# Kernel optimization log

Hardware: AMD Instinct MI355X
Metric: run time of the kernel (lower is better)

## Reference

```python
"""One inference step (DEPTH trunk layers) of a hybrid diffusion / flow-matching backbone.

Each layer: adaLN-modulated RMSNorm -> ONE combined input projection whose columns feed two
parallel head groups (16 heads of 2-D neighbourhood attention with learned relative-position
bias, and 4 FNet channel groups taking the real part of a 2-D DFT over (positions, channels)),
then concat -> ONE output projection, gated residual; then adaLN-modulated RMSNorm -> dense
SwiGLU FFN, gated residual. One final RMSNorm. Context tokens form an un-noised prefix
processed by the same weights, modulated by c_ctx, reading only context; latent tokens attend
in one softmax to their grid neighbourhood plus all context keys.

Inputs:
  x_prompt (BATCH, SEQ, D_MODEL)             context tokens of new requests (group i)
  x_sample (DEC_BATCH, DEC_SEQ, D_MODEL)     full noisy latent grid of other requests (group ii)
  cache_k  (DEC_BATCH, DEPTH, PAST_LEN, N_HEADS, HEAD_DIM)  cached context keys
  cache_v  (DEC_BATCH, DEPTH, PAST_LEN, N_HEADS, HEAD_DIM)  cached context values
  c        (DEC_BATCH, D_MODEL)              conditioning vectors of group ii
  c_ctx    (D_MODEL,)                        learned modulation vector for context tokens
  per-layer weights with leading DEPTH dim, final_g (D_MODEL,)
Returns the tuple (y_prompt, y_sample, new_cache_k, new_cache_v):
  y_prompt    (BATCH, SEQ, D_MODEL)
  y_sample    (DEC_BATCH, DEC_SEQ, D_MODEL)
  new_cache_k (BATCH, DEPTH, SEQ, N_HEADS, HEAD_DIM)
  new_cache_v (BATCH, DEPTH, SEQ, N_HEADS, HEAD_DIM)
"""
import jax
import jax.numpy as jnp
from jax import lax
import numpy as np

D_MODEL = 4096
BATCH = 32
SEQ = 256
DEPTH = 1
DEC_BATCH = 4
DEC_SEQ = 2048
PAST_LEN = 256

GRID_W = 64
D_ATT = D_MODEL // 2
D_FOURIER = D_MODEL - D_ATT
D_MIX = D_ATT + D_FOURIER
HEAD_DIM = 128
N_HEADS = D_ATT // HEAD_DIM
N_FGROUPS = 4
FGROUP_DIM = D_FOURIER // N_FGROUPS
WIN_H = 8
WIN_W = 16
D_FF = ((8 * D_MODEL + 3 * 256 - 1) // (3 * 256)) * 256
Q_BLOCK = 128
EPS = 1e-6
NEG_INF = -1e30


def rmsnorm(x, g):
    xf = x.astype(jnp.float32)
    y = xf * lax.rsqrt(jnp.mean(xf * xf, axis=-1, keepdims=True) + EPS)
    return (y * g.astype(jnp.float32)).astype(x.dtype)


def ada_mod(cvec, w_ada, b_ada):
    m = jax.nn.silu(cvec) @ w_ada + b_ada
    return jnp.split(m[:, None, :], 6, axis=-1)


def modulate(h, shift, scale):
    return h * (1 + scale) + shift


def swiglu(h, w_gate, w_up, w_down):
    return (jax.nn.silu(h @ w_gate) * (h @ w_up)) @ w_down


def mixer_split(h, w_in):
    b, t, _ = h.shape
    proj = h @ w_in
    q, k, v, u = jnp.split(proj, [D_ATT, 2 * D_ATT, 3 * D_ATT], axis=-1)
    return (q.reshape(b, t, N_HEADS, HEAD_DIM), k.reshape(b, t, N_HEADS, HEAD_DIM),
            v.reshape(b, t, N_HEADS, HEAD_DIM), u)


def fourier_mix(u):
    b, t, _ = u.shape
    ug = u.reshape(b, t, N_FGROUPS, FGROUP_DIM).astype(jnp.float32)
    f = jnp.fft.fft2(ug, axes=(1, 3), norm="ortho").real
    return f.reshape(b, t, D_FOURIER).astype(u.dtype)


def _dense_attend(q, k, v):
    s = jnp.einsum("bqhd,bkhd->bhqk", q, k).astype(jnp.float32) * (HEAD_DIM ** -0.5)
    p = jax.nn.softmax(s, axis=-1).astype(v.dtype)
    return jnp.einsum("bhqk,bkhd->bqhd", p, v)


def context_attention(q, k, v):
    b, s, h, d = q.shape
    qb = q.reshape(b, s // Q_BLOCK, Q_BLOCK, h, d).transpose(1, 0, 2, 3, 4)
    o = lax.map(lambda qi: _dense_attend(qi, k, v), qb)
    return o.transpose(1, 0, 2, 3, 4).reshape(b, s, h * d)


def neighbourhood_attention(q, k, v, k_ctx, v_ctx, rpb):
    b, t, h, d = q.shape
    rows = t // GRID_W
    win_h = min(WIN_H, rows)
    n_loc = win_h * GRID_W
    col = np.arange(GRID_W)
    cstart = np.clip(col - WIN_W // 2, 0, GRID_W - WIN_W)
    col_mask = (col[None, :] >= cstart[:, None]) & (col[None, :] < cstart[:, None] + WIN_W)
    dc_idx = jnp.asarray(np.clip(col[None, :] - col[:, None] + WIN_W - 1, 0, 2 * WIN_W - 2))
    mask = jnp.asarray(np.tile(col_mask, (1, win_h)))
    r = np.arange(rows)
    rstart = np.clip(r - WIN_H // 2, 0, rows - win_h)
    key_rows = rstart[:, None] + np.arange(win_h)[None, :]
    dr_idx = key_rows - r[:, None] + WIN_H - 1
    qg = q.reshape(b, rows, GRID_W, h, d).transpose(1, 0, 2, 3, 4)
    kg = k.reshape(b, rows, GRID_W, h, d)
    vg = v.reshape(b, rows, GRID_W, h, d)
    scale = d ** -0.5

    def row_block(args):
        q_r, rows_r, dr_r = args
        k_win = jnp.take(kg, rows_r, axis=1).reshape(b, n_loc, h, d)
        v_win = jnp.take(vg, rows_r, axis=1).reshape(b, n_loc, h, d)
        bias = rpb[:, dr_r[:, None, None], dc_idx[None, :, :]]
        bias = bias.transpose(0, 2, 1, 3).reshape(h, GRID_W, n_loc).astype(jnp.float32)
        s_loc = jnp.einsum("bqhd,bkhd->bhqk", q_r, k_win).astype(jnp.float32) * scale + bias
        s_loc = jnp.where(mask, s_loc, NEG_INF)
        s_ctx = jnp.einsum("bqhd,bkhd->bhqk", q_r, k_ctx).astype(jnp.float32) * scale
        p = jax.nn.softmax(jnp.concatenate([s_loc, s_ctx], axis=-1), axis=-1).astype(v.dtype)
        return (jnp.einsum("bhqk,bkhd->bqhd", p[..., :n_loc], v_win)
                + jnp.einsum("bhqk,bkhd->bqhd", p[..., n_loc:], v_ctx))

    o = lax.map(row_block, (qg, jnp.asarray(key_rows), jnp.asarray(dr_idx)))
    return o.transpose(1, 0, 2, 3, 4).reshape(b, t, h * d)


def setup_inputs(seed: int = 0) -> dict:
    key = jax.random.key(seed)
    ks = jax.random.split(key, 17)
    f32 = jnp.float32

    def nrm(k, shape, s=1.0):
        return jax.random.normal(k, shape, f32) * s

    return {
        "x_prompt": nrm(ks[0], (BATCH, SEQ, D_MODEL)),
        "x_sample": nrm(ks[1], (DEC_BATCH, DEC_SEQ, D_MODEL)),
        "cache_k": nrm(ks[2], (DEC_BATCH, DEPTH, PAST_LEN, N_HEADS, HEAD_DIM)),
        "cache_v": nrm(ks[3], (DEC_BATCH, DEPTH, PAST_LEN, N_HEADS, HEAD_DIM)),
        "c": nrm(ks[4], (DEC_BATCH, D_MODEL)),
        "c_ctx": nrm(ks[5], (D_MODEL,)),
        "w_ada": nrm(ks[6], (DEPTH, D_MODEL, 6 * D_MODEL), 0.5 * D_MODEL ** -0.5),
        "b_ada": nrm(ks[7], (DEPTH, 6 * D_MODEL), 0.01),
        "norm1_g": 1.0 + nrm(ks[8], (DEPTH, D_MODEL), 0.02),
        "w_in": nrm(ks[9], (DEPTH, D_MODEL, 3 * D_ATT + D_FOURIER), D_MODEL ** -0.5),
        "rpb": nrm(ks[10], (DEPTH, N_HEADS, 2 * WIN_H - 1, 2 * WIN_W - 1), 0.1),
        "w_out": nrm(ks[11], (DEPTH, D_MIX, D_MODEL), D_MIX ** -0.5),
        "norm2_g": 1.0 + nrm(ks[12], (DEPTH, D_MODEL), 0.02),
        "w_gate": nrm(ks[13], (DEPTH, D_MODEL, D_FF), D_MODEL ** -0.5),
        "w_up": nrm(ks[14], (DEPTH, D_MODEL, D_FF), D_MODEL ** -0.5),
        "w_down": nrm(ks[15], (DEPTH, D_FF, D_MODEL), D_FF ** -0.5),
        "final_g": 1.0 + nrm(ks[16], (D_MODEL,), 0.02),
    }


def reference(x_prompt, x_sample, cache_k, cache_v, c, c_ctx, w_ada, b_ada, norm1_g, w_in,
              rpb, w_out, norm2_g, w_gate, w_up, w_down, final_g):
    xp = x_prompt
    xs = x_sample
    new_k = []
    new_v = []
    for l in range(DEPTH):
        sh1, sc1, g1, sh2, sc2, g2 = ada_mod(c_ctx[None, :], w_ada[l], b_ada[l])
        h = modulate(rmsnorm(xp, norm1_g[l]), sh1, sc1)
        q, k, v, u = mixer_split(h, w_in[l])
        mix = jnp.concatenate([context_attention(q, k, v), fourier_mix(u)], axis=-1)
        xp = xp + g1 * (mix @ w_out[l])
        h = modulate(rmsnorm(xp, norm2_g[l]), sh2, sc2)
        xp = xp + g2 * swiglu(h, w_gate[l], w_up[l], w_down[l])
        new_k.append(k)
        new_v.append(v)
        sh1, sc1, g1, sh2, sc2, g2 = ada_mod(c, w_ada[l], b_ada[l])
        h = modulate(rmsnorm(xs, norm1_g[l]), sh1, sc1)
        q, k, v, u = mixer_split(h, w_in[l])
        att = neighbourhood_attention(q, k, v, cache_k[:, l], cache_v[:, l], rpb[l])
        mix = jnp.concatenate([att, fourier_mix(u)], axis=-1)
        xs = xs + g1 * (mix @ w_out[l])
        h = modulate(rmsnorm(xs, norm2_g[l]), sh2, sc2)
        xs = xs + g2 * swiglu(h, w_gate[l], w_up[l], w_down[l])
    y_prompt = rmsnorm(xp, final_g)
    y_sample = rmsnorm(xs, final_g)
    new_cache_k = jnp.stack(new_k, axis=1)
    new_cache_v = jnp.stack(new_v, axis=1)
    return (y_prompt, y_sample, new_cache_k, new_cache_v)
```

## Files before the change

kernel.hip:

```cpp
#include <hip/hip_runtime.h>
#include <hip/hip_bf16.h>
#include <cstdio>
#include <cstdint>

#ifndef MK_N_LAUNCHES
#define MK_N_LAUNCHES 1
#endif

constexpr int DM = 4096, NTOK = 16384, NPROMPT = 8192, DATT = 2048, DFF = 11008, NH = 16, HD = 128;
constexpr int NMODV = 5, MODW = 6 * DM;
constexpr int KSPLIT = 16, KSPLIT2 = 32, MODC1 = 8192;
constexpr float EPS = 1e-6f;

constexpr size_t MiB = 1u << 20;
constexpr size_t WS_CTL = 0, CTL_ZERO_BYTES = 1 * MiB;
constexpr size_t WS_MODP = 1 * MiB;
constexpr size_t WS_MOD = 9 * MiB;
constexpr size_t WS_WIN = 10 * MiB;
constexpr size_t WS_WOUT = WS_WIN + 64 * MiB;
constexpr size_t WS_WGU = WS_WOUT + 32 * MiB;
constexpr size_t WS_WD = WS_WGU + 172 * MiB;
constexpr size_t WS_CK = WS_WD + 86 * MiB;
constexpr size_t WS_CV = WS_CK + 4 * MiB;
constexpr size_t WS_DT256 = WS_CV + 4 * MiB;
// ... 135 lines not shown
struct EpiF2x {
    static constexpr bool PERM = true; bf16_t* MIX;
    __device__ __forceinline__ void operator()(const f32x4 (&acc)[2][2][4][2], const Unit& u, int wr, int wc, int fr, int fq) const {
        const int mir = u.pn >> 1, c0 = (u.pn & 1) * 256;
#pragma unroll
        for (int ai = 0; ai < 2; ++ai) { const int R0 = u.pm * 256 + ai * HALF; int T, tok0, kt0;
            if (R0 < 4096) { T = 256; tok0 = (R0 >> 7) * 256; kt0 = 0; } else { const int Rp = R0 - 4096; T = 2048; tok0 = NPROMPT + (Rp >> 10) * 2048; kt0 = Rp & 1023; }
            const int tok = tok0 + (mir ? T - kt0 : kt0);
            store_half_bf16(acc[ai], MIX + (size_t)tok * DM + DATT + u.z * 512 + c0, mir ? -(long)DM : (long)DM, kt0 == 0 ? 0 : -1, wr, wc, fr, fq); }
    }
};
struct EpiDelta {
    static constexpr bool PERM = true;
    bf16_t* Dl; const float* gate;
    __device__ __forceinline__ void operator()(const f32x4 (&acc)[2][2][4][2], const Unit& u, int wr, int wc, int fr, int fq) const {
        const int bidx = u.pm < 32 ? 0 : 1 + ((u.pm - 32) >> 3);
        const int col0 = u.pn * 256 + wc * 32 + 8 * fq;
        const float* gp = gate + (size_t)bidx * MODW + col0;
        f32x4 gv[2][2];
#pragma unroll
        for (int bj = 0; bj < 2; ++bj)
#pragma unroll
            for (int n = 0; n < 2; ++n) gv[bj][n] = *(const f32x4*)(gp + bj * HALF + 4 * n);
        bf16_t* p0 = Dl + (size_t)(u.pm * 256 + wr * 64 + fr) * DM + col0;
#pragma unroll
        for (int ai = 0; ai < 2; ++ai)
#pragma unroll
            for (int m = 0; m < 4; ++m) { bf16_t* rowp = p0 + (size_t)(ai * HALF + m * 16) * DM;
#pragma unroll
                for (int bj = 0; bj < 2; ++bj) { const f32x4 v0 = acc[ai][bj][m][0] * gv[bj][0], v1 = acc[ai][bj][m][1] * gv[bj][1];
                    u32x4 w; w.x = cvt_pk_bf16(v0[0], v0[1]); w.y = cvt_pk_bf16(v0[2], v0[3]); w.z = cvt_pk_bf16(v1[0], v1[1]); w.w = cvt_pk_bf16(v1[2], v1[3]);
                    *(u32x4*)(rowp + bj * HALF) = w; } }
    }
};
struct EpiSwiglu {
    static constexpr bool PERM = true; bf16_t* ACT;
    static __device__ __forceinline__ float sw(float g, float u) { return g * __builtin_amdgcn_rcpf(1.0f + __builtin_amdgcn_exp2f(-1.4426950408889634f * g)) * u; }
    __device__ __forceinline__ void operator()(const f32x4 (&acc)[2][2][4][2], const Unit& u, int wr, int wc, int fr, int fq) const {
        bf16_t* p0 = ACT + ((size_t)(u.pm * (DFF / 64) + u.pn * 2 + (wc >> 1)) * 256 + wr * 64 + fr) * 64 + (wc & 1) * 32 + 8 * fq;
#pragma unroll
        for (int ai = 0; ai < 2; ++ai)
#pragma unroll
            for (int m = 0; m < 4; ++m) { const f32x4 g0 = acc[ai][0][m][0], g1 = acc[ai][0][m][1], u0 = acc[ai][1][m][0], u1 = acc[ai][1][m][1];
                u32x4 w; w.x = cvt_pk_bf16(sw(g0[0], u0[0]), sw(g0[1], u0[1])); w.y = cvt_pk_bf16(sw(g0[2], u0[2]), sw(g0[3], u0[3]));
                w.z = cvt_pk_bf16(sw(g1[0], u1[0]), sw(g1[1], u1[1])); w.w = cvt_pk_bf16(sw(g1[2], u1[2]), sw(g1[3], u1[3]));
                __builtin_nontemporal_store(w, (u32x4*)(p0 + (size_t)(ai * HALF + m * 16) * 64)); }
    }
};

__device__ __forceinline__ void wht8(float (&a)[8]) {
#pragma unroll
    for (int st = 1; st < 8; st <<= 1)
#pragma unroll
        for (int i = 0; i < 8; ++i) if (!(i & st)) { const float x = a[i], y = a[i | st]; a[i] = x + y; a[i | st] = x - y; }
#pragma unroll
    for (int i = 0; i < 8; ++i) a[i] *= 0.35355339059327373f;
}
struct EpiKV8 {
    static constexpr bool PERM = true; bf16_t* QKV; const float* sA; const float* sW;
    __device__ __forceinline__ void operator()(const f32x4 (&acc)[2][2][4][2], const Unit& u, int wr, int wc, int fr, int fq) const {
        typedef int v4i_ __attribute__((ext_vector_type(4)));
        const int t = u.pn >> 3, colt = (u.pn & 7) * 256, row0 = u.pm * 256 + wr * 64 + fr, col0 = colt + wc * 32 + 8 * fq;
        const float* swp = sW + (size_t)(u.pn - 8) * 256 + wc * 32 + 8 * fq;
        f32x4 sc[2][2];
#pragma unroll
        for (int bj = 0; bj < 2; ++bj)
#pragma unroll
            for (int n = 0; n < 2; ++n) sc[bj][n] = *(const f32x4*)(swp + bj * HALF + 4 * n);
        bf16_t* p0 = QKV + (size_t)t * NTOK * DATT + (size_t)row0 * DATT + col0;
#pragma unroll
        for (int ai = 0; ai < 2; ++ai)
#pragma unroll
            for (int m = 0; m < 4; ++m) { bf16_t* rowp = p0 + (size_t)(ai * HALF + m * 16) * DATT; const float sr = sA[row0 + ai * HALF + m * 16];
#pragma unroll
                for (int bj = 0; bj < 2; ++bj) { const v4i_ i0 = __builtin_bit_cast(v4i_, acc[ai][bj][m][0]), i1 = __builtin_bit_cast(v4i_, acc[ai][bj][m][1]); f32x4 v0, v1;
#pragma unroll
                    for (int e = 0; e < 4; ++e) { v0[e] = (float)i0[e] * (sr * sc[bj][0][e]); v1[e] = (float)i1[e] * (sr * sc[bj][1][e]); }
                    u32x4 w; w.x = cvt_pk_bf16(v0[0], v0[1]); w.y = cvt_pk_bf16(v0[2], v0[3]); w.z = cvt_pk_bf16(v1[0], v1[1]); w.w = cvt_pk_bf16(v1[2], v1[3]);
                    *(u32x4*)(rowp + bj * HALF) = w; } }
    }
};
struct EpiQ8 {
    static constexpr bool PERM = true; bf16_t* Q; const float* sA; const float* sW;
    __device__ __forceinline__ void operator()(const f32x4 (&acc)[2][2][4][2], const Unit& u, int wr, int wc, int fr, int fq) const {
        typedef int v4i_ __attribute__((ext_vector_type(4)));
        const int row0 = u.pm * 256 + wr * 64 + fr, col0 = u.pn * 256 + wc * 32 + 8 * fq;
        f32x4 sc[2][2];
#pragma unroll
        for (int bj = 0; bj < 2; ++bj)
#pragma unroll
            for (int n = 0; n < 2; ++n) sc[bj][n] = *(const f32x4*)(sW + col0 + bj * HALF + 4 * n);
        bf16_t* p0 = Q + (size_t)row0 * DATT + col0;
#pragma unroll
        for (int ai = 0; ai < 2; ++ai)
#pragma unroll
            for (int m = 0; m < 4; ++m) { bf16_t* rowp = p0 + (size_t)(ai * HALF + m * 16) * DATT; const float sr = sA[row0 + ai * HALF + m * 16];
#pragma unroll
                for (int bj = 0; bj < 2; ++bj) { const v4i_ i0 = __builtin_bit_cast(v4i_, acc[ai][bj][m][0]), i1 = __builtin_bit_cast(v4i_, acc[ai][bj][m][1]); f32x4 v0, v1;
#pragma unroll
                    for (int e = 0; e < 4; ++e) { v0[e] = (float)i0[e] * (sr * sc[bj][0][e]); v1[e] = (float)i1[e] * (sr * sc[bj][1][e]); }
                    u32x4 w; w.x = cvt_pk_bf16(v0[0], v0[1]); w.y = cvt_pk_bf16(v0[2], v0[3]); w.z = cvt_pk_bf16(v1[0], v1[1]); w.w = cvt_pk_bf16(v1[2], v1[3]);
                    *(u32x4*)(rowp + bj * HALF) = w; } }
    }
};
struct EpiUT8 {
    static constexpr bool PERM = true; bf16_t* UT; const float* sRow; const float* sCol;
    __device__ __forceinline__ void operator()(const f32x4 (&acc)[2][2][4][2], const Unit& u, int wr, int wc, int fr, int fq) const {
        typedef int v4i_ __attribute__((ext_vector_type(4)));
        const int row0 = u.pm * 256 + wr * 64 + fr, col0 = u.pn * 256 + wc * 32 + 8 * fq;
        f32x4 sc[2][2];
#pragma unroll
        for (int bj = 0; bj < 2; ++bj)
#pragma unroll
            for (int n = 0; n < 2; ++n) sc[bj][n] = *(const f32x4*)(sCol + col0 + bj * HALF + 4 * n);
        bf16_t* p0 = UT + (size_t)row0 * NTOK + col0;
#pragma unroll
        for (int ai = 0; ai < 2; ++ai)
#pragma unroll
            for (int m = 0; m < 4; ++m) { bf16_t* rowp = p0 + (size_t)(ai * HALF + m * 16) * NTOK; const float sr = sRow[row0 + ai * HALF + m * 16];
#pragma unroll
                for (int bj = 0; bj < 2; ++bj) { const v4i_ i0 = __builtin_bit_cast(v4i_, acc[ai][bj][m][0]), i1 = __builtin_bit_cast(v4i_, acc[ai][bj][m][1]); f32x4 v0, v1;
#pragma unroll
                    for (int e = 0; e < 4; ++e) { v0[e] = (float)i0[e] * (sr * sc[bj][0][e]); v1[e] = (float)i1[e] * (sr * sc[bj][1][e]); }
                    u32x4 w; w.x = cvt_pk_bf16(v0[0], v0[1]); w.y = cvt_pk_bf16(v0[2], v0[3]); w.z = cvt_pk_bf16(v1[0], v1[1]); w.w = cvt_pk_bf16(v1[2], v1[3]);
                    *(u32x4*)(rowp + bj * HALF) = w; } }
    }
};
struct EpiDelta8 {
    static constexpr bool PERM = true; bf16_t* Dl; const float* gate; const float* sA; const float* sW;
    __device__ __forceinline__ void operator()(const f32x4 (&acc)[2][2][4][2], const Unit& u, int wr, int wc, int fr, int fq) const {
        typedef int v4i_ __attribute__((ext_vector_type(4)));
        const int bidx = u.pm < 32 ? 0 : 1 + ((u.pm - 32) >> 3);
        const int col0 = u.pn * 256 + wc * 32 + 8 * fq;
        const float* gp = gate + (size_t)bidx * MODW + col0; const float* swp = sW + col0;
        f32x4 gv[2][2];
#pragma unroll
        for (int bj = 0; bj < 2; ++bj)
#pragma unroll
            for (int n = 0; n < 2; ++n) gv[bj][n] = *(const f32x4*)(gp + bj * HALF + 4 * n) * *(const f32x4*)(swp + bj * HALF + 4 * n);
        bf16_t* p0 = Dl + (size_t)(u.pm * 256 + wr * 64 + fr) * DM + col0; const float* sap = sA + (size_t)u.pm * 256 + wr * 64 + fr;
#pragma unroll
        for (int ai = 0; ai < 2; ++ai)
#pragma unroll
            for (int m = 0; m < 4; ++m) { bf16_t* rowp = p0 + (size_t)(ai * HALF + m * 16) * DM; const float sa = sap[ai * HALF + m * 16];
#pragma unroll
                for (int bj = 0; bj < 2; ++bj) { const v4i_ i0 = __builtin_bit_cast(v4i_, acc[ai][bj][m][0]), i1 = __builtin_bit_cast(v4i_, acc[ai][bj][m][1]); f32x4 v0, v1;
#pragma unroll
                    for (int e = 0; e < 4; ++e) { v0[e] = (float)i0[e] * (sa * gv[bj][0][e]); v1[e] = (float)i1[e] * (sa * gv[bj][1][e]); }
                    u32x4 w; w.x = cvt_pk_bf16(v0[0], v0[1]); w.y = cvt_pk_bf16(v0[2], v0[3]); w.z = cvt_pk_bf16(v1[0], v1[1]); w.w = cvt_pk_bf16(v1[2], v1[3]);
                    *(u32x4*)(rowp + bj * HALF) = w; } }
    }
};
struct EpiSwiglu8 {
    static constexpr bool PERM = true; bf16_t* ACT; const float* sA; const float* sW; unsigned* rowmax;
    __device__ __forceinline__ void operator()(const f32x4 (&acc)[2][2][4][2], const Unit& u, int wr, int wc, int fr, int fq) const {
        typedef int v4i_ __attribute__((ext_vector_type(4)));
        bf16_t* p0 = ACT + ((size_t)(u.pm * (DFF / 64) + u.pn * 2 + (wc >> 1)) * 256 + wr * 64 + fr) * 64 + (wc & 1) * 32 + 8 * fq;
        const float* swp = sW + (size_t)u.pn * 256 + wc * 32 + 8 * fq;
        const f32x4 sg0 = *(const f32x4*)swp, sg1 = *(const f32x4*)(swp + 4), su0 = *(const f32x4*)(swp + HALF), su1 = *(const f32x4*)(swp + HALF + 4);
        const int row0 = u.pm * 256 + wr * 64 + fr; const float* sap = sA + row0;
#pragma unroll
        for (int ai = 0; ai < 2; ++ai)
#pragma unroll
            for (int m = 0; m < 4; ++m) { const float sa = sap[ai * HALF + m * 16];
                const v4i_ ig0 = __builtin_bit_cast(v4i_, acc[ai][0][m][0]), ig1 = __builtin_bit_cast(v4i_, acc[ai][0][m][1]), iu0 = __builtin_bit_cast(v4i_, acc[ai][1][m][0]), iu1 = __builtin_bit_cast(v4i_, acc[ai][1][m][1]);
                float a[8];
#pragma unroll
                for (int e = 0; e < 4; ++e) { a[e] = EpiSwiglu::sw((float)ig0[e] * (sa * sg0[e]), (float)iu0[e] * (sa * su0[e])); a[4 + e] = EpiSwiglu::sw((float)ig1[e] * (sa * sg1[e]), (float)iu1[e] * (sa * su1[e])); }
                wht8(a);
                u32x4 w; w.x = cvt_pk_bf16(a[0], a[1]); w.y = cvt_pk_bf16(a[2], a[3]); w.z = cvt_pk_bf16(a[4], a[5]); w.w = cvt_pk_bf16(a[6], a[7]);
                *(u32x4*)(p0 + (size_t)(ai * HALF + m * 16) * 64) = w;
                float mx = fmaxf(fmaxf(fmaxf(fabsf(a[0]), fabsf(a[1])), fmaxf(fabsf(a[2]), fabsf(a[3]))), fmaxf(fmaxf(fabsf(a[4]), fabsf(a[5])), fmaxf(fabsf(a[6]), fabsf(a[7]))));
                mx = fmaxf(mx, __shfl_xor(mx, 16)); mx = fmaxf(mx, __shfl_xor(mx, 32));
                if (fq == 0) __hip_atomic_fetch_max(rowmax + row0 + ai * HALF + m * 16, cvt_pk_bf16(mx, mx) << 16, __ATOMIC_RELAXED, __HIP_MEMORY_SCOPE_AGENT); }
    }
};

template <class Epi, class Sched, bool ALIGN_EPI, bool I8 = false>
__device__ __forceinline__ void gemm_phase(PG8_LAS unsigned char* lds, const Gemm g, const Sched& S, const Epi& E) {
    const int tid = threadIdx.x, wid = __builtin_amdgcn_readfirstlane(tid >> 6), lane = tid & 63, wr = wid >> 2, wc = wid & 3, fr = lane & 15, fq = lane >> 4;
    const int K = g.K, nt = K / BK;
    unsigned voffA[2], voffB[2];
#pragma unroll
    for (int i = 0; i < 2; ++i) { int R, C; stage_rc(tid * 16 + i * 8192, R, C); const int Rb = Epi::PERM ? ((R & ~31) + perm32(R & 31)) : R;
        voffA[i] = (unsigned)(R * g.lda + C) * 2u; voffB[i] = (unsigned)(Rb * g.ldb + C) * 2u; }
    const size_t kstepA = g.kstepA, kstepB = g.kstepB, hstepA = g.hstepA, hstepB = g.hstepB;
    const unsigned ldsw = (unsigned)wid * 1024u;
    const int aoff = lds_byte(wr * 64 + fr, fq * 8), boff = lds_byte(wc * 32 + fr, fq * 8);
#define PG8_SA(b, h) (((b) * 2 + (h)) * HTB)
#define PG8_SB(b, h) ((4 + (b) * 2 + (h)) * HTB)
#define PG8_STAGE(bufoff, gbase, voff) do { _Pragma("unroll") for (int _i = 0; _i < 2; ++_i) \
        __builtin_amdgcn_global_load_lds((const unsigned*)((const char*)(gbase) + (voff)[_i]), (PG8_LAS unsigned*)(lds + (bufoff) + ldsw + _i * 8192), 16, 0, 0); } while (0)
#define PG8_STAGEB(bufoff, gbase, voff) do { _Pragma("unroll") for (int _i = 0; _i < 2; ++_i) \
        __builtin_amdgcn_global_load_lds((const unsigned*)((const char*)(gbase) + (voff)[_i]), (PG8_LAS unsigned*)(lds + (bufoff) + ldsw + _i * 8192), 16, 0, 0); } while (0)
#define PG8_LDA(dst, b, h) do { _Pragma("unroll") for (int m = 0; m < 4; ++m) _Pragma("unroll") for (int k = 0; k < 2; ++k) dst[m][k] = *(const PG8_LAS bf16x8*)(lds + PG8_SA(b, h) + aoff + m * 2048 + k * 1024); } while (0)
#define PG8_LDB(dst, b, h) do { _Pragma("unroll") for (int n = 0; n < 2; ++n) _Pragma("unroll") for (int k = 0; k < 2; ++k) dst[n][k] = *(const PG8_LAS bf16x8*)(lds + PG8_SB(b, h) + boff + n * 2048 + k * 1024); } while (0)
#define PG8_MMA(ai, bj, At, Bt) do { __builtin_amdgcn_s_setprio(1); _Pragma("unroll") for (int m = 0; m < 4; ++m) _Pragma("unroll") for (int n = 0; n < 2; ++n) _Pragma("unroll") for (int k = 0; k < 2; ++k) { \
        if constexpr (I8) { typedef int v4i_ __attribute__((ext_vector_type(4))); \
            acc[ai][bj][m][n] = __builtin_bit_cast(f32x4, __builtin_amdgcn_mfma_i32_16x16x64_i8(__builtin_bit_cast(v4i_, Bt[n][k]), __builtin_bit_cast(v4i_, At[m][k]), __builtin_bit_cast(v4i_, acc[ai][bj][m][n]), 0, 0, 0)); } \
        else acc[ai][bj][m][n] = __builtin_amdgcn_mfma_f32_16x16x32_bf16(Bt[n][k], At[m][k], acc[ai][bj][m][n], 0, 0, 0); } __builtin_amdgcn_s_setprio(0); } while (0)
#define PG8_WAIT_V(n) asm volatile("s_waitcnt vmcnt(" #n ")" ::: "memory")
#define PG8_WAIT_L(n) asm volatile("s_waitcnt lgkmcnt(" #n ")" ::: "memory")
#define PG8_BAR __builtin_amdgcn_s_barrier()
#define PG8_SCHED __builtin_amdgcn_sched_barrier(0)
    Unit cur, nxt; int ui = 0;
    if (!S.next(0, cur)) return;
    f32x4 acc[2][2][4][2];
#pragma unroll
    for (int a = 0; a < 2; ++a)
#pragma unroll
        for (int b = 0; b < 2; ++b)
#pragma unroll
            for (int m = 0; m < 4; ++m)
#pragma unroll
                for (int n = 0; n < 2; ++n) acc[a][b][m][n] = (f32x4){0.f, 0.f, 0.f, 0.f};
    bf16x8 At[4][2], B0[2][2], B1[2][2];
    const char* cA = cur.a; const char* cB = cur.b;
    PG8_STAGEB(PG8_SB(0, 0), cB, voffB); PG8_STAGEB(PG8_SB(0, 1), cB + hstepB, voffB); PG8_STAGE(PG8_SA(0, 0), cA, voffA); PG8_STAGE(PG8_SA(0, 1), cA + hstepA, voffA);
    if (wr == 1) PG8_BAR;
    PG8_WAIT_V(2); PG8_BAR;
    PG8_STAGEB(PG8_SB(1, 0), cB + kstepB, voffB); PG8_STAGE(PG8_SA(1, 0), cA + kstepA, voffA); PG8_STAGEB(PG8_SB(1, 1), cB + hstepB + kstepB, voffB);
    PG8_WAIT_V(6); PG8_BAR;
    for (;;) {
        const bool has_next = S.next(ui + 1, nxt);
        const char* nA = has_next ? nxt.a : cA; const char* nB = has_next ? nxt.b : cB;
        for (int t = 0; t < nt; t += 2) {
            const bool last = (t == nt - 2);
            const char* a1 = cA + (size_t)(t + 1) * kstepA;
            const char* a2 = last ? nA : cA + (size_t)(t + 2) * kstepA; const char* b2 = last ? nB : cB + (size_t)(t + 2) * kstepB;
            const char* a3 = a2 + kstepA; const char* b3 = b2 + kstepB;
            PG8_LDB(B0, 0, 0); PG8_LDB(B1, 0, 1); PG8_SCHED; PG8_LDA(At, 0, 0); PG8_STAGE(PG8_SA(1, 1), a1 + hstepA, voffA);
            PG8_WAIT_V(8); PG8_WAIT_L(0); PG8_BAR; PG8_MMA(0, 0, At, B0); PG8_MMA(0, 1, At, B1); PG8_BAR; PG8_SCHED;
            PG8_LDA(At, 0, 1); PG8_STAGEB(PG8_SB(0, 0), b2, voffB); PG8_STAGEB(PG8_SB(0, 1), b2 + hstepB, voffB); PG8_STAGE(PG8_SA(0, 0), a2, voffA);
            PG8_WAIT_V(8); PG8_WAIT_L(0); PG8_BAR; PG8_MMA(1, 0, At, B0); PG8_MMA(1, 1, At, B1); PG8_BAR; PG8_SCHED;
            PG8_LDB(B0, 1, 0); PG8_LDB(B1, 1, 1); PG8_SCHED; PG8_LDA(At, 1, 0); PG8_STAGE(PG8_SA(0, 1), a2 + hstepA, voffA);
            PG8_WAIT_V(8); PG8_WAIT_L(0); PG8_BAR; PG8_MMA(0, 0, At, B0); PG8_MMA(0, 1, At, B1); PG8_BAR; PG8_SCHED;
            PG8_LDA(At, 1, 1); PG8_STAGEB(PG8_SB(1, 0), b3, voffB); PG8_STAGEB(PG8_SB(1, 1), b3 + hstepB, voffB); PG8_STAGE(PG8_SA(1, 0), a3, voffA);
            PG8_WAIT_V(8); PG8_WAIT_L(0); PG8_BAR; PG8_MMA(1, 0, At, B0); PG8_MMA(1, 1, At, B1); PG8_BAR; PG8_SCHED;
        }
        if constexpr (ALIGN_EPI) { if (wr == 0) PG8_BAR; }
        E(acc, cur, wr, wc, fr, fq);
        if (!has_next) break;
#pragma unroll
        for (int a = 0; a < 2; ++a)
#pragma unroll
            for (int b = 0; b < 2; ++b)
#pragma unroll
                for (int m = 0; m < 4; ++m)
#pragma unroll
                    for (int n = 0; n < 2; ++n) acc[a][b][m][n] = (f32x4){0.f, 0.f, 0.f, 0.f};
        cur = nxt; cA = nA; cB = nB; ++ui;
        if constexpr (ALIGN_EPI) { if (wr == 1) PG8_BAR; }
    }
    PG8_WAIT_V(0);
    if constexpr (!ALIGN_EPI) { if (wr == 0) PG8_BAR; }
    PG8_BAR;
#undef PG8_SA
#undef PG8_SB
#undef PG8_STAGE
#undef PG8_STAGEB
#undef PG8_LDA
#undef PG8_LDB
#undef PG8_MMA
#undef PG8_WAIT_V
#undef PG8_WAIT_L
#undef PG8_BAR
#undef PG8_SCHED
}
}

namespace att {
using bf16x8 = __attribute__((ext_vector_type(8))) short;
using s16x4  = __attribute__((ext_vector_type(4))) short;
using f32x16 = __attribute__((ext_vector_type(16))) float;
using u32x4  = __attribute__((ext_vector_type(4))) unsigned;
constexpr int D = 128, NW = 8, QBLK = 32, KVBLK = 64;
constexpr float SCALE = 0.088388347648318440f;
constexpr float THR = 8.f;
constexpr int LDQ = DATT, LDK = DATT, LDO = DM;
constexpr size_t SHM_V = KVBLK * D * 2, SHM_K = KVBLK * D * 2;
constexpr int OFF_WS = 2 * SHM_V + 2 * SHM_K, OFF_TAB = OFF_WS + NW * 64 * 4, OFF_OST = OFF_TAB + 15 * 128 * 4, OST_PITCH = 272, OST_WAVE = 32 * OST_PITCH, SHM_ATTN = OFF_OST + NW * OST_WAVE;
constexpr float NEG = -1e30f, M_INIT = -1e4f;
#define KSWZ(row, colB) ((row) * 256 + ((colB) ^ (((row) & 7) << 4)))
#define SBAR() __builtin_amdgcn_sched_barrier(0)
__device__ __forceinline__ int crow(int r, int hi) { return (r & 3) + 8 * (r >> 2) + 4 * hi; }
__device__ __forceinline__ unsigned cvtpk(float lo, float hi) { unsigned r; asm volatile("v_cvt_pk_bf16_f32 %0, %1, %2" : "=v"(r) : "v"(lo), "v"(hi)); return r; }

__device__ __forceinline__ void partialSM(f32x16& p0, f32x16& p1, float& m_reg, float& mn, float& alpha) {
  constexpr float C = SCALE * 1.4426950408889634f;
  float pmax = p0[0];
#pragma unroll
  for (int r = 1; r < 16; ++r) pmax = fmaxf(pmax, p0[r]);
#pragma unroll
  for (int r = 0; r < 16; ++r) pmax = fmaxf(pmax, p1[r]);
  { auto rr = __builtin_amdgcn_permlane32_swap(__float_as_uint(pmax), __float_as_uint(pmax), false, false);
    pmax = fmaxf(__uint_as_float(rr[0]), __uint_as_float(rr[1])); }
  if (__builtin_expect(__all(pmax - m_reg <= THR / SCALE), 1)) { mn = m_reg; alpha = 1.f; }
  else { mn = fmaxf(m_reg, pmax); alpha = __builtin_amdgcn_exp2f((m_reg - mn) * C); m_reg = mn; }
  float mnC = -mn * C;
#pragma unroll
  for (int r = 0; r < 16; ++r) p0[r] = fmaf(p0[r], C, mnC);
#pragma unroll
  for (int r = 0; r < 16; ++r) p1[r] = fmaf(p1[r], C, mnC);
#pragma unroll
  for (int r = 0; r < 16; ++r) p0[r] = __builtin_amdgcn_exp2f(p0[r]);
}
__device__ __forceinline__ void finishSM(f32x16& p0, f32x16& p1, float alpha, float& l_reg, bf16x8& pa0, bf16x8& pa1, bf16x8& pa2, bf16x8& pa3) {
#pragma unroll
  for (int r = 0; r < 16; ++r) p1[r] = __builtin_amdgcn_exp2f(p1[r]);
  float ps = 0;
#pragma unroll
  for (int r = 0; r < 16; ++r) ps += p0[r];
#pragma unroll
  for (int r = 0; r < 16; ++r) ps += p1[r];
  { auto rr = __builtin_amdgcn_permlane32_swap(__float_as_uint(ps), __float_as_uint(ps), false, false);
    ps = __uint_as_float(rr[0]) + __uint_as_float(rr[1]); }
  l_reg = l_reg * alpha + ps;
#define PK4(P, BASE, OUT) do { unsigned a0 = cvtpk(P[BASE + 0], P[BASE + 1]), a1 = cvtpk(P[BASE + 2], P[BASE + 3]);   \
    unsigned b0 = cvtpk(P[BASE + 4], P[BASE + 5]), b1 = cvtpk(P[BASE + 6], P[BASE + 7]);                              \
    auto r0 = __builtin_amdgcn_permlane32_swap(a0, b0, false, false); auto r1 = __builtin_amdgcn_permlane32_swap(a1, b1, false, false); \
    u32x4 w = {r0[0], r1[0], r0[1], r1[1]}; OUT = *reinterpret_cast<bf16x8*>(&w); } while (0)
  PK4(p0, 0, pa0); PK4(p0, 8, pa1); PK4(p1, 0, pa2); PK4(p1, 8, pa3);
#undef PK4
}
__device__ __forceinline__ void qkt(f32x16& p0, f32x16& p1, const char* Ks, const bf16x8* qr, int r32, int hi) {
  p0 = f32x16{}; p1 = f32x16{};
#pragma unroll
// ... 445 lines not shown
#pragma unroll
            for (int e = 0; e < 8; ++e) { const int ph = (kf * (t0 + e)) & (T - 1); const float ang = (float)ph * (2.0f / (float)T);
                vals[e] = sgn * nrm * (is_sin ? sinpif(ang) : cospif(ang)); }
            v4u o; o.x = pk2(vals[0], vals[1]); o.y = pk2(vals[2], vals[3]); o.z = pk2(vals[4], vals[5]); o.w = pk2(vals[6], vals[7]);
            *(GAS v4u*)dst = o;
        }
    }
    SEAM(0);

    if (IN(1)) {
        LAS float* A1 = (LAS float*)L; LAS float* B1 = A1 + DM;
        for (int rc = bx; rc < NTOK / 64; rc += G) {
            const int bidx = rc < 128 ? 0 : 1 + ((rc - 128) >> 5);
            __syncthreads();
#pragma unroll 1
            for (int col = tid; col < DM; col += 512) { float sh = args.b_ada[col], sc = args.b_ada[DM + col];
#pragma unroll
                for (int k = 0; k < KSPLIT; ++k) { const float* mp = MODP + ((size_t)(k * NMODV + bidx)) * MODW; sh += mp[col]; sc += mp[DM + col]; }
                A1[col] = args.norm1_g[col] * (1.0f + sc); B1[col] = sh; }
            __syncthreads();
#pragma unroll 1
            for (int i = 0; i < 8; ++i) { const int row = rc * 64 + wave * 8 + i;
                const float* xr = row < NPROMPT ? args.x_prompt + (size_t)row * DM : args.x_sample + (size_t)(row - NPROMPT) * DM;
                norm_mod_row_dual(xr, H + (size_t)row * DM, H8a + (size_t)row * DM, SHa + row, A1, B1, lane); }
        }
        __syncthreads();
        { LAS float* scr = (LAS float*)(L + wave * 16896);
          for (int it = bx * 8 + wave; it < 2 * 64 * 32; it += G * 8) { const bool isq = it >= 64 * 32; const int r = isq ? it - 64 * 32 : it, kb = r / 32, nb = r % 32;
              quant_item<16, false>(args.w_in, 8192, kb, (isq ? 0 : 6144) + nb * 64, (isq ? AMAXQ : AMAXU) + nb * 64, 2048, (isq ? Wqq8 : Wu8) + (size_t)(nb * 64) * DM + kb * 64, (size_t)DM, (isq ? SWqq : SWu) + nb * 64, scr, lane); } }
        for (int n = bx * 8 + wave; n < 2 * DATT; n += G * 8) quant_row_bf16(WinT + (size_t)(DATT + n) * DM, Wkv8 + (size_t)n * DM, SWkv + n, lane);
    }
    SEAM(1);

    if (IN(2)) {
        const int gw2 = bx * 8 + wave; LAS float* scr2 = (LAS float*)(L + wave * 16640);
        { const pg8::Gemm g = pg8::gemm_rowmajor(DM, DM, DM); pg8::QkvSched S; S.init(G, bx, H, WinT, 0, 2);
          pg8::EpiQKV E{QKV, OUTKV};
          pg8::gemm_phase<pg8::EpiQKV, pg8::QkvSched, true>(L, g, S, E); }
        __syncthreads(); late_slice(args, WinT, WoutT, WguT, WdT, MODP2, AMAXP, AMAXO, AMAXD, 0, G, gw2, scr2, lane); __syncthreads();
        if (G == 256) { const pg8::Gemm g = pg8::gemm_rowmajor(DM / 2, DM / 2, DM / 2); pg8::TileSched S;
          S.init(32, 16, 1, G, bx, H8a + (size_t)32 * 256 * DM, Wkv8, (size_t)256 * DM, (size_t)256 * DM, 0, 0); S.pm0 = 32; S.pn0 = 8;
          pg8::EpiKV8 E{QKV, SHa, SWkv};
          pg8::gemm_phase<pg8::EpiKV8, pg8::TileSched, true, true>(L, g, S, E); }
        else { const pg8::Gemm g = pg8::gemm_rowmajor(DM, DM, DM); pg8::QkvSched S; S.init(G, bx, H, WinT, 2, 1 << 20);
          pg8::EpiQKV E{QKV, OUTKV};
          pg8::gemm_phase<pg8::EpiQKV, pg8::QkvSched, true>(L, g, S, E); }
        __syncthreads(); late_slice(args, WinT, WoutT, WguT, WdT, MODP2, AMAXP, AMAXO, AMAXD, 1, G, gw2, scr2, lane); __syncthreads();
        { const pg8::Gemm g = pg8::gemm_rowmajor(DM / 2, DM / 2, DM / 2); pg8::TileSched S; S.init(64, 8, 1, G, bx, H8a, Wqq8, (size_t)256 * DM, (size_t)256 * DM, 0, 0);
          pg8::EpiQ8 E{QKV, SHa, SWqq};
          pg8::gemm_phase<pg8::EpiQ8, pg8::TileSched, true, true>(L, g, S, E); }
        { const pg8::Gemm g = pg8::gemm_rowmajor(DM / 2, DM / 2, DM / 2); pg8::TileSched S; S.init(8, 64, 1, G, bx, Wu8, H8a, (size_t)256 * DM, (size_t)256 * DM, 0, 0);
          pg8::EpiUT8 E{UT, SWu, SHa};
          pg8::gemm_phase<pg8::EpiUT8, pg8::TileSched, true, true>(L, g, S, E); }
    }
    SEAM(2);

    if (IN(3)) {
        const bf16* Qb = QKV; const bf16* Kb = QKV + (size_t)NTOK * DATT; const bf16* Vb = QKV + (size_t)2 * NTOK * DATT;
        for (int u = bx; u < 512; u += G) {
            const int b = u >> 4, h = u & 15; const size_t ro = (size_t)(b * 256) * DATT + h * HD;
            att::AttnUnit U{Qb + ro, Kb + ro, Vb + ro, Kb + ro, Vb + ro, MIX + (size_t)(b * 256) * DM + h * HD, nullptr, 4, 0, 0, 0};
            att::attn_unit<false>(U, (char*)lds);
        }
        for (int u = bx; u < 512; u += G) {
            const int rb = u & 7, h = (u >> 3) & 15, b = u >> 7, r0 = rb * 4;
            const int kr0 = rb == 0 ? 0 : (rb == 7 ? 24 : r0 - 4), n0 = (rb == 0 || rb == 7) ? 8 : 12;
            const size_t tok0 = NPROMPT + (size_t)b * 2048; const size_t co = (size_t)(b * 256) * DATT + h * HD;
            att::AttnUnit U{Qb + (tok0 + r0 * 64) * DATT + h * HD, Kb + (tok0 + kr0 * 64) * DATT + h * HD, Vb + (tok0 + kr0 * 64) * DATT + h * HD,
                            CK + co, CV + co, MIX + (tok0 + r0 * 64) * DM + h * HD, args.rpb + h * 15 * 31, n0, 4, r0, kr0};
            att::attn_unit<true>(U, (char*)lds);
        }
        __syncthreads();
        { const pg8::Gemm g = pg8::gemm_rowmajor(256, NTOK, 256); pg8::TileSched S; S.init(1, 8, 32, G, bx, DT256, UT, (size_t)256 * 256 * 2, (size_t)256 * NTOK * 2, 0, (size_t)256 * 2);
          pg8::EpiY2 E{Y, 128, 0};
          pg8::gemm_phase<pg8::EpiY2, pg8::TileSched, true>(L, g, S, E); }
        { const pg8::Gemm g = pg8::gemm_rowmajor(2048, NTOK, 2048); pg8::TileSched S; S.init(8, 8, 4, G, bx, DT2048, UT + NPROMPT, (size_t)256 * 2048 * 2, (size_t)256 * NTOK * 2, 0, (size_t)2048 * 2);
          pg8::EpiY2 E{Y, 1024, 4096};
          pg8::gemm_phase<pg8::EpiY2, pg8::TileSched, true>(L, g, S, E); }
    }
    SEAM(3);

    if (IN(4)) {
        for (int idx = bx * 512 + tid; idx < NMODV * MODW; idx += G * 512) { const int v = idx / MODW, j = idx % MODW; float sm = args.b_ada[j];
            if (j < MODC1) {
#pragma unroll
                for (int k = 0; k < KSPLIT; ++k) sm += MODP[((size_t)(k * NMODV + v)) * MODW + j]; }
            else {
#pragma unroll 8
                for (int k = 0; k < KSPLIT2; ++k) sm += MODP2[((size_t)(k * NMODV + v)) * (MODW - MODC1) + (j - MODC1)]; }
            MOD[idx] = sm; }
        { LAS float* scr = (LAS float*)(L + wave * 16896);
          for (int it = bx * 8 + wave; it < TR_I_OUT; it += G * 8) { const int kb = it / 64, nb = it % 64; quant_item<16, false>(args.w_out, DM, kb, nb * 64, AMAXO + nb * 64, DM, Wo8 + (size_t)(nb * 64) * DM + kb * 64, (size_t)DM, SWo + nb * 64, scr, lane); } }
        __syncthreads();
        for (int t = bx * 8 + wave; t < 36 * 4 * 2 * 8; t += G * 8) {
            const int chunk = t & 7, which = (t >> 3) & 1, g = (t >> 4) & 3, bb = t >> 6;
            int R, T, tok0; if (bb < 32) { R = bb * 128; T = 256; tok0 = bb * 256; } else { R = 4096 + (bb - 32) * 1024; T = 2048; tok0 = NPROMPT + (bb - 32) * 2048; }
            const GAS v4u* yp = (const GAS v4u*)(Y + (size_t)R * DM + g * 1024 + which * 512);
            const int kc = chunk * 64 + lane; const GAS v4u* dp = (const GAS v4u*)(D2 + (size_t)kc * 1024);
            float a0 = 0.f, a1 = 0.f;
#pragma unroll 16
            for (int c8 = 0; c8 < 64; ++c8) { const v4u y = yp[c8], d = dp[c8];
                a0 += __uint_as_float(y.x << 16) * __uint_as_float(d.x << 16); a1 += __uint_as_float(y.x & 0xffff0000u) * __uint_as_float(d.x & 0xffff0000u);
                a0 += __uint_as_float(y.y << 16) * __uint_as_float(d.y << 16); a1 += __uint_as_float(y.y & 0xffff0000u) * __uint_as_float(d.y & 0xffff0000u);
                a0 += __uint_as_float(y.z << 16) * __uint_as_float(d.z << 16); a1 += __uint_as_float(y.z & 0xffff0000u) * __uint_as_float(d.z & 0xffff0000u);
                a0 += __uint_as_float(y.w << 16) * __uint_as_float(d.w << 16); a1 += __uint_as_float(y.w & 0xffff0000u) * __uint_as_float(d.w & 0xffff0000u); }
            MIX[(size_t)(tok0 + (which ? (T >> 1) : 0)) * DM + DATT + g * 512 + kc] = (bf16)f2bf(a0 + a1);
        }
        const pg8::Gemm g = pg8::gemm_rowmajor(DM, 1024, 1024); pg8::TileSched S; S.init(32, 4, 4, G, bx, Y, D2, (size_t)256 * DM * 2, (size_t)256 * 1024 * 2, (size_t)1024 * 2, 0);
        pg8::EpiF2x E{MIX};
        pg8::gemm_phase<pg8::EpiF2x, pg8::TileSched, true>(L, g, S, E);
    }
    SEAM(4);

    if (IN(5)) {
        for (int row = bx * 8 + wave; row < NTOK; row += G * 8) quant_row_bf16(MIX + (size_t)row * DM, MIX8 + (size_t)row * DM, SMq + row, lane);
        for (int n = bx * 512 + tid; n < DM; n += G * 512) { float am = 0.f;
#pragma unroll
            for (int p = 0; p < 43; ++p) am = fmaxf(am, AMAXD[(size_t)p * DM + n]);
            SWd[n] = am * (1.0f / 127.0f); }
    }
    SEAM(5);

    if (IN(6)) {
        const pg8::Gemm g = pg8::gemm_rowmajor(DM / 2, DM / 2, DM / 2); pg8::TileSched S; S.init(64, 16, 1, G, bx, MIX8, Wo8, (size_t)256 * DM, (size_t)256 * DM, 0, 0);
        pg8::EpiDelta8 E{DL1, MOD + 2 * DM, SMq, SWo};
        pg8::gemm_phase<pg8::EpiDelta8, pg8::TileSched, true, true>(L, g, S, E);
    }
    SEAM(6);

    if (IN(7)) {
        LAS float* A1 = (LAS float*)L; LAS float* B1 = A1 + DM;
        for (int rc = bx; rc < NTOK / 64; rc += G) {
            const int bidx = rc < 128 ? 0 : 1 + ((rc - 128) >> 5);
            __syncthreads();
#pragma unroll 2
            for (int col = tid; col < DM; col += 512) { const float* mp = MOD + (size_t)bidx * MODW; A1[col] = args.norm2_g[col] * (1.0f + mp[4 * DM + col]); B1[col] = mp[3 * DM + col]; }
            __syncthreads();
#pragma unroll 1
            for (int i = 0; i < 8; ++i) { const int row = rc * 64 + wave * 8 + i;
                const float* xr = row < NPROMPT ? args.x_prompt + (size_t)row * DM : args.x_sample + (size_t)(row - NPROMPT) * DM;
                norm_quant_row(xr, DL1 + (size_t)row * DM, H8 + (size_t)row * DM, SAq + row, A1, B1, lane); }
        }
        __syncthreads();
        { LAS float* scr = (LAS float*)(L + wave * 16896);
          for (int it = bx * 8 + wave; it < 2 * TR_I_G; it += G * 8) { const bool up = it >= TR_I_G; const int r = up ? it - TR_I_G : it; const int kb = r / 172, n0 = (r % 172) * 64, r0 = gu_row(n0, up); quant_item<16, false>(up ? args.w_up : args.w_gate, DFF, kb, n0, AMAXP + r0, 22016, Wq8 + (size_t)r0 * DM + kb * 64, (size_t)DM, SWq + r0, scr, lane); } }
        { LAS float* scr = (LAS float*)(L + wave * 16896);
          for (int it = bx * 8 + wave; it < TR_I_D; it += G * 8) { const int kb = it / 64, nb = it % 64;
              quant_item<0, true>(args.w_down, DM, kb, nb * 64, nullptr, 0, Wd8 + ((size_t)((nb >> 2) * (DFF / 128) + (kb >> 1)) * 256 + (nb & 3) * 64) * 128 + (kb & 1) * 64, (size_t)128, SWd + nb * 64, scr, lane); } }
    }
    SEAM(7);

    if (IN(8)) {
        const pg8::Gemm g = pg8::gemm_rowmajor(DM / 2, DM / 2, DM / 2); pg8::TileSched S; S.init(64, 86, 1, G, bx, H8, Wq8, (size_t)256 * DM, (size_t)256 * DM, 0, 0);
        pg8::EpiSwiglu8 E{ACT, SAq, SWq, ROWMAX};
        pg8::gemm_phase<pg8::EpiSwiglu8, pg8::TileSched, true, true>(L, g, S, E);
    }
    SEAM(8);

    if (IN(9)) {
        for (int it = bx * 8 + wave; it < 64 * (DFF / 128); it += G * 8) { const int kt8 = (DFF / 128) - 1 - it / 64, pm = it % 64;
            const bf16* src = ACT + (size_t)(pm * (DFF / 64) + 2 * kt8) * 256 * 64; signed char* dst = ACT8 + (size_t)(pm * (DFF / 128) + kt8) * 256 * 128; const int c = lane & 7;
            const bf16* srcl = src + (size_t)(c >> 2) * 256 * 64 + (c & 3) * 16;
            if (kt8 == 0 && c == 0) { for (int j = 0; j < 32; ++j) { const int row = (lane >> 3) + 8 * j; SActq[pm * 256 + row] = __uint_as_float(ROWMAX[pm * 256 + row]) * (1.0f / 127.0f); } }
#pragma unroll 1
            for (int j0 = 0; j0 < 32; j0 += 8) {
                v4u r0[8], r1[8]; float rm[8];
#pragma unroll
                for (int jj = 0; jj < 8; ++jj) { const int row = (lane >> 3) + 8 * (j0 + jj); rm[jj] = __uint_as_float(ROWMAX[pm * 256 + row]);
                    r0[jj] = __builtin_nontemporal_load((const GAS v4u*)(srcl + row * 64)); r1[jj] = __builtin_nontemporal_load((const GAS v4u*)(srcl + row * 64 + 8)); }
#pragma unroll
                for (int jj = 0; jj < 8; ++jj) { const int row = (lane >> 3) + 8 * (j0 + jj); const float iv = rm[jj] > 0.f ? 127.0f * __builtin_amdgcn_rcpf(rm[jj]) : 0.f;
                    const unsigned w8[8] = {r0[jj].x, r0[jj].y, r0[jj].z, r0[jj].w, r1[jj].x, r1[jj].y, r1[jj].z, r1[jj].w}; unsigned o4[4];
#pragma unroll
                    for (int e = 0; e < 4; ++e) o4[e] = q8x4(__uint_as_float(w8[2 * e] << 16), __uint_as_float(w8[2 * e] & 0xffff0000u), __uint_as_float(w8[2 * e + 1] << 16), __uint_as_float(w8[2 * e + 1] & 0xffff0000u), iv);
                    v4u o; o.x = o4[0]; o.y = o4[1]; o.z = o4[2]; o.w = o4[3]; *(GAS v4u*)(dst + (size_t)row * 128 + c * 16) = o; }
            }
        }
    }
    SEAM(9);

    if (IN(10)) {
        const pg8::Gemm g{64, 64, DFF / 2, (size_t)32768, (size_t)32768, (size_t)16384, (size_t)16384};
        pg8::TileSched S; S.init(64, 16, 1, G, bx, ACT8, Wd8, (size_t)256 * DFF, (size_t)256 * DFF, 0, 0);
        S.wgm = 2;
        pg8::EpiDelta8 E{DL2, MOD + 5 * DM, SActq, SWd};
        pg8::gemm_phase<pg8::EpiDelta8, pg8::TileSched, true, true>(L, g, S, E);
    }
    SEAM(10);

    if (IN(11)) {
        for (int row = bx * 8 + wave; row < NTOK; row += G * 8) {
            const float* xrow = row < NPROMPT ? args.x_prompt + (size_t)row * DM : args.x_sample + (size_t)(row - NPROMPT) * DM;
            const GAS f32x4* xr = (const GAS f32x4*)xrow + lane; const GAS f32x4* gr = (const GAS f32x4*)args.final_g + lane;
            const GAS v2u* d1 = (const GAS v2u*)(DL1 + (size_t)row * DM) + lane; const GAS v2u* d2 = (const GAS v2u*)(DL2 + (size_t)row * DM) + lane;
            GAS f32x4* yr = (GAS f32x4*)(OUTY + (size_t)row * DM) + lane;
            f32x4 v[16]; float s = 0.f;
#pragma unroll
            for (int j = 0; j < 16; ++j) { v[j] = add_bf4(add_bf4(__builtin_nontemporal_load(xr + 64 * j), __builtin_nontemporal_load(d1 + 64 * j)), __builtin_nontemporal_load(d2 + 64 * j)); s += (v[j].x * v[j].x + v[j].y * v[j].y) + (v[j].z * v[j].z + v[j].w * v[j].w); }
            const float rstd = 1.0f / sqrtf(wave_sum(s) * (1.f / DM) + EPS);
#pragma unroll
            for (int j = 0; j < 16; ++j) __builtin_nontemporal_store(v[j] * rstd * gr[64 * j], yr + 64 * j);
        }
    }
#undef IN
#undef SEAM
}

extern "C" void kernel_launch(void* const* d_in, const int* in_sizes, int n_in, void* d_out, int out_size, void* d_ws, size_t ws_size, hipStream_t stream) {
    static int grid = 0;
    if (grid == 0) {
        if (n_in != 17 || ws_size < WS_END) { fprintf(stderr, "kernel_launch: need 17 inputs and >= %zu bytes of workspace; got %d, %zu\n", (size_t)WS_END, n_in, ws_size); grid = -1; return; }
        int dev = 0, cus = 0, per_cu = 0;
        if (hipGetDevice(&dev) != hipSuccess || hipDeviceGetAttribute(&cus, hipDeviceAttributeMultiprocessorCount, dev) != hipSuccess) { grid = -1; return; }
        if (hipFuncSetAttribute((const void*)mega_fwd, hipFuncAttributeMaxDynamicSharedMemorySize, LDS_BYTES) != hipSuccess) { fprintf(stderr, "kernel_launch: hipFuncSetAttribute failed\n"); grid = -1; return; }
        if (hipOccupancyMaxActiveBlocksPerMultiprocessor(&per_cu, (const void*)mega_fwd, 512, LDS_BYTES) != hipSuccess || per_cu < 1)
            fprintf(stderr, "kernel_launch: note: occupancy query reports %d workgroups per CU\n", per_cu);
        (void)hipGetLastError();
        grid = cus;
    }
    if (grid < 0) return;
    if (hipMemsetAsync((char*)d_ws + WS_CTL, 0, CTL_ZERO_BYTES, stream) != hipSuccess) return;
    Args a{};
    a.x_prompt = (const float*)d_in[0]; a.x_sample = (const float*)d_in[1]; a.cache_k = (const float*)d_in[2]; a.cache_v = (const float*)d_in[3];
    a.c = (const float*)d_in[4]; a.c_ctx = (const float*)d_in[5]; a.w_ada = (const float*)d_in[6]; a.b_ada = (const float*)d_in[7]; a.norm1_g = (const float*)d_in[8];
    a.w_in = (const float*)d_in[9]; a.rpb = (const float*)d_in[10]; a.w_out = (const float*)d_in[11]; a.norm2_g = (const float*)d_in[12];
    a.w_gate = (const float*)d_in[13]; a.w_up = (const float*)d_in[14]; a.w_down = (const float*)d_in[15]; a.final_g = (const float*)d_in[16];
    a.out = (float*)d_out; a.ws = (unsigned char*)d_ws;
    constexpr int NPH = 12;
    if (MK_N_LAUNCHES == 1) {
        a.ph_lo = 0; a.ph_hi = NPH;
        hipLaunchKernelGGL(mega_fwd, dim3(grid), dim3(512), LDS_BYTES, stream, a);
    } else {
        for (int p = 0; p < NPH; ++p) { a.ph_lo = p; a.ph_hi = p + 1; hipLaunchKernelGGL(mega_fwd, dim3(grid), dim3(512), LDS_BYTES, stream, a);
        }
    }
    const hipError_t le = hipPeekAtLastError();
    if (le != hipSuccess) fprintf(stderr, "kernel_launch: launch failed: %s\n", hipGetErrorName(le));
}
```

Measured before the change: 3.772 ms.

## Move WHT and row-max from SwiGLU epilogue into row-wise quantisation pass

The SwiGLU GEMM epilogue now writes plain row-major bf16 activations with nontemporal stores and no longer applies the 8-point Hadamard transform or issues per-row atomic max updates. The quantisation phase becomes one wave per row: it loads the whole row into registers, applies the WHT, reduces the row max with shuffles, and writes int8 output in the tiled layout. This removes global atomics and their contention from the GEMM epilogue. In exchange the quant pass does more work per row and uses many registers (22 vectors per lane), which can lower occupancy. Row scale rounding via bf16 is kept so the numerics should match.

```diff
diff --git a/kernel.hip b/kernel.hip
--- a/kernel.hip
+++ b/kernel.hip
@@ -311,13 +311,13 @@
     }
 };
 struct EpiSwiglu8 {
-    static constexpr bool PERM = true; bf16_t* ACT; const float* sA; const float* sW; unsigned* rowmax;
+    static constexpr bool PERM = true; bf16_t* ACT; const float* sA; const float* sW;
     __device__ __forceinline__ void operator()(const f32x4 (&acc)[2][2][4][2], const Unit& u, int wr, int wc, int fr, int fq) const {
         typedef int v4i_ __attribute__((ext_vector_type(4)));
-        bf16_t* p0 = ACT + ((size_t)(u.pm * (DFF / 64) + u.pn * 2 + (wc >> 1)) * 256 + wr * 64 + fr) * 64 + (wc & 1) * 32 + 8 * fq;
+        bf16_t* p0 = ACT + (size_t)(u.pm * 256 + wr * 64 + fr) * DFF + u.pn * 128 + wc * 32 + 8 * fq;
         const float* swp = sW + (size_t)u.pn * 256 + wc * 32 + 8 * fq;
         const f32x4 sg0 = *(const f32x4*)swp, sg1 = *(const f32x4*)(swp + 4), su0 = *(const f32x4*)(swp + HALF), su1 = *(const f32x4*)(swp + HALF + 4);
-        const int row0 = u.pm * 256 + wr * 64 + fr; const float* sap = sA + row0;
+        const float* sap = sA + (size_t)u.pm * 256 + wr * 64 + fr;
 #pragma unroll
         for (int ai = 0; ai < 2; ++ai)
 #pragma unroll
@@ -326,12 +326,8 @@
                 float a[8];
 #pragma unroll
                 for (int e = 0; e < 4; ++e) { a[e] = EpiSwiglu::sw((float)ig0[e] * (sa * sg0[e]), (float)iu0[e] * (sa * su0[e])); a[4 + e] = EpiSwiglu::sw((float)ig1[e] * (sa * sg1[e]), (float)iu1[e] * (sa * su1[e])); }
-                wht8(a);
                 u32x4 w; w.x = cvt_pk_bf16(a[0], a[1]); w.y = cvt_pk_bf16(a[2], a[3]); w.z = cvt_pk_bf16(a[4], a[5]); w.w = cvt_pk_bf16(a[6], a[7]);
-                *(u32x4*)(p0 + (size_t)(ai * HALF + m * 16) * 64) = w;
-                float mx = fmaxf(fmaxf(fmaxf(fabsf(a[0]), fabsf(a[1])), fmaxf(fabsf(a[2]), fabsf(a[3]))), fmaxf(fmaxf(fabsf(a[4]), fabsf(a[5])), fmaxf(fabsf(a[6]), fabsf(a[7]))));
-                mx = fmaxf(mx, __shfl_xor(mx, 16)); mx = fmaxf(mx, __shfl_xor(mx, 32));
-                if (fq == 0) __hip_atomic_fetch_max(rowmax + row0 + ai * HALF + m * 16, cvt_pk_bf16(mx, mx) << 16, __ATOMIC_RELAXED, __HIP_MEMORY_SCOPE_AGENT); }
+                __builtin_nontemporal_store(w, (u32x4*)(p0 + (size_t)(ai * HALF + m * 16) * DFF)); }
     }
 };
 
@@ -1083,29 +1079,33 @@
 
     if (IN(8)) {
         const pg8::Gemm g = pg8::gemm_rowmajor(DM / 2, DM / 2, DM / 2); pg8::TileSched S; S.init(64, 86, 1, G, bx, H8, Wq8, (size_t)256 * DM, (size_t)256 * DM, 0, 0);
-        pg8::EpiSwiglu8 E{ACT, SAq, SWq, ROWMAX};
+        pg8::EpiSwiglu8 E{ACT, SAq, SWq};
         pg8::gemm_phase<pg8::EpiSwiglu8, pg8::TileSched, true, true>(L, g, S, E);
     }
     SEAM(8);
 
     if (IN(9)) {
-        for (int it = bx * 8 + wave; it < 64 * (DFF / 128); it += G * 8) { const int kt8 = (DFF / 128) - 1 - it / 64, pm = it % 64;
-            const bf16* src = ACT + (size_t)(pm * (DFF / 64) + 2 * kt8) * 256 * 64; signed char* dst = ACT8 + (size_t)(pm * (DFF / 128) + kt8) * 256 * 128; const int c = lane & 7;
-            const bf16* srcl = src + (size_t)(c >> 2) * 256 * 64 + (c & 3) * 16;
-            if (kt8 == 0 && c == 0) { for (int j = 0; j < 32; ++j) { const int row = (lane >> 3) + 8 * j; SActq[pm * 256 + row] = __uint_as_float(ROWMAX[pm * 256 + row]) * (1.0f / 127.0f); } }
-#pragma unroll 1
-            for (int j0 = 0; j0 < 32; j0 += 8) {
-                v4u r0[8], r1[8]; float rm[8];
-#pragma unroll
-                for (int jj = 0; jj < 8; ++jj) { const int row = (lane >> 3) + 8 * (j0 + jj); rm[jj] = __uint_as_float(ROWMAX[pm * 256 + row]);
-                    r0[jj] = __builtin_nontemporal_load((const GAS v4u*)(srcl + row * 64)); r1[jj] = __builtin_nontemporal_load((const GAS v4u*)(srcl + row * 64 + 8)); }
-#pragma unroll
-                for (int jj = 0; jj < 8; ++jj) { const int row = (lane >> 3) + 8 * (j0 + jj); const float iv = rm[jj] > 0.f ? 127.0f * __builtin_amdgcn_rcpf(rm[jj]) : 0.f;
-                    const unsigned w8[8] = {r0[jj].x, r0[jj].y, r0[jj].z, r0[jj].w, r1[jj].x, r1[jj].y, r1[jj].z, r1[jj].w}; unsigned o4[4];
-#pragma unroll
-                    for (int e = 0; e < 4; ++e) o4[e] = q8x4(__uint_as_float(w8[2 * e] << 16), __uint_as_float(w8[2 * e] & 0xffff0000u), __uint_as_float(w8[2 * e + 1] << 16), __uint_as_float(w8[2 * e + 1] & 0xffff0000u), iv);
-                    v4u o; o.x = o4[0]; o.y = o4[1]; o.z = o4[2]; o.w = o4[3]; *(GAS v4u*)(dst + (size_t)row * 128 + c * 16) = o; }
-            }
+        for (int row = bx * 8 + wave; row < NTOK; row += G * 8) {
+            const GAS v4u* src = (const GAS v4u*)(ACT + (size_t)row * DFF) + lane; v4u r[22]; float mx = 0.f;
+#pragma unroll
+            for (int i = 0; i < 22; ++i) r[i] = (i < 21 || lane < 32) ? __builtin_nontemporal_load(src + 64 * i) : (v4u){0u, 0u, 0u, 0u};
+#pragma unroll
+            for (int i = 0; i < 22; ++i) { float a[8] = {__uint_as_float(r[i].x << 16), __uint_as_float(r[i].x & 0xffff0000u), __uint_as_float(r[i].y << 16), __uint_as_float(r[i].y & 0xffff0000u),
+                                                     __uint_as_float(r[i].z << 16), __uint_as_float(r[i].z & 0xffff0000u), __uint_as_float(r[i].w << 16), __uint_as_float(r[i].w & 0xffff0000u)};
+                pg8::wht8(a);
+                r[i].x = pg8::cvt_pk_bf16(a[0], a[1]); r[i].y = pg8::cvt_pk_bf16(a[2], a[3]); r[i].z = pg8::cvt_pk_bf16(a[4], a[5]); r[i].w = pg8::cvt_pk_bf16(a[6], a[7]);
+                mx = fmaxf(mx, fmaxf(fmaxf(fmaxf(fabsf(a[0]), fabsf(a[1])), fmaxf(fabsf(a[2]), fabsf(a[3]))), fmaxf(fmaxf(fabsf(a[4]), fabsf(a[5])), fmaxf(fabsf(a[6]), fabsf(a[7]))))); }
+#pragma unroll
+            for (int o = 1; o < 64; o <<= 1) mx = fmaxf(mx, __shfl_xor(mx, o));
+            const float rm = __uint_as_float(pg8::cvt_pk_bf16(mx, mx) << 16);
+            const float iv = rm > 0.f ? 127.0f / rm : 0.f;
+            if (lane == 0) SActq[row] = rm * (1.0f / 127.0f);
+            signed char* dst = ACT8 + ((size_t)(row >> 8) * (DFF / 128) * 256 + (row & 255)) * 128;
+#pragma unroll
+            for (int i = 0; i < 22; ++i) if (i < 21 || lane < 32) { const int ch = lane + 64 * i;
+                v2u o; o.x = q8x4(__uint_as_float(r[i].x << 16), __uint_as_float(r[i].x & 0xffff0000u), __uint_as_float(r[i].y << 16), __uint_as_float(r[i].y & 0xffff0000u), iv);
+                o.y = q8x4(__uint_as_float(r[i].z << 16), __uint_as_float(r[i].z & 0xffff0000u), __uint_as_float(r[i].w << 16), __uint_as_float(r[i].w & 0xffff0000u), iv);
+                *(GAS v2u*)(dst + (size_t)(ch >> 4) * 256 * 128 + (ch & 15) * 8) = o; }
         }
     }
     SEAM(9);
```

Result: no change. 3.730 ms, median of 2 (-1.1%).
